# Kernel tuning notes

Measured on AMD Instinct MI355X. Metric: run time of the kernel, lower is better.

The kernel has to match this reference:

```python
"""Hybrid bidirectional encoder layer (DeepNorm post-LN, Griffin-style gated parallel branches).

Inputs:  x   (BATCH, SEQ, D_MODEL) float32 residual stream
         mem (BATCH, 256, D_MODEL) float32 memory tokens
         plus learned parameters (per-layer tensors carry a leading DEPTH axis).
Output:  (BATCH, SEQ, D_MODEL)

Per layer:
  token-mixing sublayer  h <- LN(alpha*h + W_o( sum_i sigmoid(h W_g_i + b_g_i) * (branch_i W_br_i) ))
     branch A: differential attention (8 heads, 2 softmax maps per head, learned lambda)
     branch B: windowed GQA (8 q heads / 2 kv heads, |i-j|<=128, learned per-head sink logit)
     branch C: cross-attention into 256 memory tokens (4 heads)
     A and B add the shared T5 relative-position bias to their logits.
  channel sublayer       h <- LN(alpha*h + ConvGEGLU(h)) with a centred depthwise conv (width 3).
"""
import math
import jax, jax.numpy as jnp
from jax import lax
import numpy as np

D_MODEL = 2048
BATCH = 4
SEQ = 2048
DEPTH = 1

N_MEM = 256
HEAD_DIM = D_MODEL // 16
BRANCH_W = D_MODEL // 2
N_BRANCH = 3
DIFF_HEADS = 8
DIFF_QK = HEAD_DIM // 2
DIFF_V = HEAD_DIM
WIN_HEADS = 8
WIN_KV_HEADS = 2
WIN_DIM = HEAD_DIM
WINDOW = 128
BLOCK = 128
MEM_HEADS = 4
MEM_DIM = BRANCH_W // MEM_HEADS
SEG_DIFF_Q = DIFF_HEADS * 2 * DIFF_QK
SEG_DIFF_K = DIFF_HEADS * 2 * DIFF_QK
SEG_DIFF_V = DIFF_HEADS * DIFF_V
SEG_WIN_Q = WIN_HEADS * WIN_DIM
SEG_WIN_K = WIN_KV_HEADS * WIN_DIM
SEG_WIN_V = WIN_KV_HEADS * WIN_DIM
SEG_MEM_Q = MEM_HEADS * MEM_DIM
SEGMENTS = (SEG_DIFF_Q, SEG_DIFF_K, SEG_DIFF_V, SEG_WIN_Q, SEG_WIN_K, SEG_WIN_V, SEG_MEM_Q)
IN_W = SEG_DIFF_Q + SEG_DIFF_K + SEG_DIFF_V + SEG_WIN_Q + SEG_WIN_K + SEG_WIN_V + SEG_MEM_Q
D_FF = 5504
CONV_W = 3
REL_BUCKETS = 32
REL_MAX_DIST = 128
REL_HEADS = DIFF_HEADS + WIN_HEADS
ALPHA = (2 * DEPTH) ** 0.25
BETA = (8 * DEPTH) ** -0.25
LN_EPS = 1e-5
NEG = -1e30


def layer_norm(x, g, b):
    xf = x.astype(jnp.float32)
    mu = jnp.mean(xf, axis=-1, keepdims=True)
    var = jnp.mean(jnp.square(xf - mu), axis=-1, keepdims=True)
    return ((xf - mu) * lax.rsqrt(var + LN_EPS) * g.astype(jnp.float32) + b.astype(jnp.float32)).astype(x.dtype)


def rms_norm(x, g):
    xf = x.astype(jnp.float32)
    ms = jnp.mean(jnp.square(xf), axis=-1, keepdims=True)
    return (xf * lax.rsqrt(ms + LN_EPS) * g.astype(jnp.float32)).astype(x.dtype)


def t5_bucket(rel):
    """Bidirectional T5 bucket of rel = key_pos - query_pos (int32 array)."""
    half = REL_BUCKETS // 2
    max_exact = half // 2
    ret = jnp.where(rel > 0, half, 0)
    n = jnp.abs(rel)
    nf = jnp.maximum(n, 1).astype(jnp.float32)
    large = max_exact + (jnp.log(nf / max_exact) / math.log(REL_MAX_DIST / max_exact)
                         * (half - max_exact)).astype(jnp.int32)
    large = jnp.minimum(large, half - 1)
    return ret + jnp.where(n < max_exact, n, large)


def diff_attention(q, k, v, lq1, lk1, lq2, lk2, subln_g, rel_table, lambda_init):
    """q, k: (B,S,H,2,DIFF_QK); v: (B,S,H,DIFF_V) -> (B,S,H*DIFF_V). Dense, swept in query blocks."""
    B, S = q.shape[0], q.shape[1]
    nblk = S // BLOCK
    lam = (jnp.exp(jnp.sum(lq1.astype(jnp.float32) * lk1.astype(jnp.float32)))
           - jnp.exp(jnp.sum(lq2.astype(jnp.float32) * lk2.astype(jnp.float32))) + lambda_init)
    scale = DIFF_QK ** -0.5
    table = rel_table[:, :DIFF_HEADS].astype(jnp.float32)
    kpos = jnp.arange(S)

    def one_block(i):
        qb = lax.dynamic_slice_in_dim(q, i * BLOCK, BLOCK, axis=1)
        qpos = i * BLOCK + jnp.arange(BLOCK)
        bias = jnp.transpose(table[t5_bucket(kpos[None, :] - qpos[:, None])], (2, 0, 1))
        s = jnp.einsum('bqhcd,bkhcd->bhcqk', qb, k).astype(jnp.float32) * scale + bias[None, :, None]
        p = jax.nn.softmax(s, axis=-1)
        a = p[:, :, 0] - lam * p[:, :, 1]
        return jnp.einsum('bhqk,bkhd->bqhd', a.astype(v.dtype), v)

    o = lax.map(one_block, jnp.arange(nblk))
    o = jnp.transpose(o, (1, 0, 2, 3, 4)).reshape(B, S, DIFF_HEADS, DIFF_V)
    o = rms_norm(o, subln_g) * (1.0 - lambda_init)
    return o.reshape(B, S, DIFF_HEADS * DIFF_V)


def windowed_gqa(q, k, v, sink, rel_table):
    """q: (B,S,HQ,dh); k, v: (B,S,HKV,dh) -> (B,S,HQ*dh). Banded blocks, |q-k| <= WINDOW, sink logit."""
    B, S = q.shape[0], q.shape[1]
    nblk = S // BLOCK
    G = WIN_HEADS // WIN_KV_HEADS
    scale = WIN_DIM ** -0.5
    qb = q.reshape(B, nblk, BLOCK, WIN_KV_HEADS, G, WIN_DIM)

    def band(t):
        tp = jnp.pad(t, ((0, 0), (WINDOW, WINDOW), (0, 0), (0, 0)))
        tb = tp.reshape(B, nblk + 2, BLOCK, WIN_KV_HEADS, WIN_DIM)
        return jnp.concatenate([tb[:, :-2], tb[:, 1:-1], tb[:, 2:]], axis=2)

    kb, vb = band(k), band(v)
    blk = jnp.arange(nblk)[:, None] * BLOCK
    qpos = blk + jnp.arange(BLOCK)[None, :]
    kpos = blk - WINDOW + jnp.arange(3 * BLOCK)[None, :]
    rel = kpos[:, None, :] - qpos[:, :, None]
    valid = (jnp.abs(rel) <= WINDOW) & (kpos[:, None, :] >= 0) & (kpos[:, None, :] < S)
    bias = rel_table[:, DIFF_HEADS:].astype(jnp.float32)[t5_bucket(rel)]
    bias = jnp.transpose(bias.reshape(nblk, BLOCK, 3 * BLOCK, WIN_KV_HEADS, G), (3, 4, 0, 1, 2))
    s = jnp.einsum('bnqhgd,bnkhd->bhgnqk', qb, kb).astype(jnp.float32) * scale + bias[None]
    s = jnp.where(valid, s, NEG)
    sk = sink.astype(jnp.float32).reshape(WIN_KV_HEADS, G)[None, :, :, None, None, None]
    m = jnp.maximum(jnp.max(s, axis=-1, keepdims=True), sk)
    p = jnp.exp(s - m)
    p = p / (jnp.sum(p, axis=-1, keepdims=True) + jnp.exp(sk - m))
    o = jnp.einsum('bhgnqk,bnkhd->bnqhgd', p.astype(v.dtype), vb)
    return o.reshape(B, S, WIN_HEADS * WIN_DIM)


def memory_attention(q, mk, mv):
    """q: (B,S,MH,MD); mk, mv: (B,N_MEM,MH,MD) -> (B,S,MH*MD)."""
    B, S = q.shape[0], q.shape[1]
    s = jnp.einsum('bqhd,bkhd->bhqk', q, mk).astype(jnp.float32) * (MEM_DIM ** -0.5)
    p = jax.nn.softmax(s, axis=-1)
    o = jnp.einsum('bhqk,bkhd->bqhd', p.astype(mv.dtype), mv)
    return o.reshape(B, S, MEM_HEADS * MEM_DIM)


def conv_ffn(h, w_up, conv_w, conv_b, w_down):
    """Up-projection -> centred depthwise conv (width 3) over positions -> GEGLU -> down-projection."""
    u = h @ w_up
    up = jnp.pad(u, ((0, 0), (1, 1), (0, 0)))
    u = up[:, :-2] * conv_w[0] + up[:, 1:-1] * conv_w[1] + up[:, 2:] * conv_w[2] + conv_b
    val, gate = jnp.split(u, 2, axis=-1)
    return (jax.nn.gelu(gate) * val) @ w_down


def setup_inputs(seed: int = 0) -> dict:
    key = jax.random.key(seed)
    ks = jax.random.split(key, 26)
    f32 = jnp.float32
    nrm = lambda k, shape: jax.random.normal(k, shape, f32)
    D = D_MODEL
    col_scale = jnp.concatenate([
        jnp.full((SEG_DIFF_Q + SEG_DIFF_K,), 1.0, f32),
        jnp.full((SEG_DIFF_V,), BETA, f32),
        jnp.full((SEG_WIN_Q + SEG_WIN_K,), 1.0, f32),
        jnp.full((SEG_WIN_V,), BETA, f32),
        jnp.full((SEG_MEM_Q,), 1.0, f32)]) * (D ** -0.5)
    mem_scale = jnp.concatenate([jnp.full((BRANCH_W,), 1.0, f32), jnp.full((BRANCH_W,), BETA, f32)]) * (D ** -0.5)
    return {
        "x": nrm(ks[0], (BATCH, SEQ, D)),
        "mem": nrm(ks[1], (BATCH, N_MEM, D)),
        "ln_in_g": 1.0 + 0.02 * nrm(ks[2], (D,)),
        "ln_in_b": 0.02 * nrm(ks[3], (D,)),
        "rel_table": 0.2 * nrm(ks[4], (REL_BUCKETS, REL_HEADS)),
        "w_in": nrm(ks[5], (DEPTH, D, IN_W)) * col_scale,
        "w_mem_kv": nrm(ks[6], (DEPTH, D, 2 * BRANCH_W)) * mem_scale,
        "diff_lq1": 0.1 * nrm(ks[7], (DEPTH, DIFF_QK)),
        "diff_lk1": 0.1 * nrm(ks[8], (DEPTH, DIFF_QK)),
        "diff_lq2": 0.1 * nrm(ks[9], (DEPTH, DIFF_QK)),
        "diff_lk2": 0.1 * nrm(ks[10], (DEPTH, DIFF_QK)),
        "diff_subln_g": 1.0 + 0.02 * nrm(ks[11], (DEPTH, DIFF_V)),
        "win_sink": 0.5 * nrm(ks[12], (DEPTH, WIN_HEADS)),
        "w_gate": nrm(ks[13], (DEPTH, D, N_BRANCH * D)) * (D ** -0.5),
        "b_gate": 0.02 * nrm(ks[14], (DEPTH, N_BRANCH * D)),
        "w_branch": nrm(ks[15], (DEPTH, N_BRANCH, BRANCH_W, D)) * (BRANCH_W ** -0.5),
        "w_o": nrm(ks[16], (DEPTH, D, D)) * (BETA * D ** -0.5),
        "ln1_g": 1.0 + 0.02 * nrm(ks[17], (DEPTH, D)),
        "ln1_b": 0.02 * nrm(ks[18], (DEPTH, D)),
        "w_up": nrm(ks[19], (DEPTH, D, 2 * D_FF)) * (D ** -0.5),
        "conv_w": nrm(ks[20], (DEPTH, CONV_W, 2 * D_FF)) * (CONV_W ** -0.5),
        "conv_b": 0.02 * nrm(ks[21], (DEPTH, 2 * D_FF)),
        "w_down": nrm(ks[22], (DEPTH, D_FF, D)) * (BETA * D_FF ** -0.5),
        "ln2_g": 1.0 + 0.02 * nrm(ks[23], (DEPTH, D)),
        "ln2_b": 0.02 * nrm(ks[24], (DEPTH, D)),
    }


def reference(x, mem, ln_in_g, ln_in_b, rel_table, w_in, w_mem_kv, diff_lq1, diff_lk1, diff_lq2,
              diff_lk2, diff_subln_g, win_sink, w_gate, b_gate, w_branch, w_o, ln1_g, ln1_b,
              w_up, conv_w, conv_b, w_down, ln2_g, ln2_b):
    B, S, _ = x.shape
    NM = mem.shape[1]
    split_points = np.cumsum(SEGMENTS)[:-1].tolist()
    h = layer_norm(x, ln_in_g, ln_in_b)
    for l in range(DEPTH):
        lambda_init = 0.8 - 0.6 * math.exp(-0.3 * l)
        proj = h @ w_in[l]
        dq, dk, dv, wq, wk, wv, mq = jnp.split(proj, split_points, axis=-1)
        a = diff_attention(dq.reshape(B, S, DIFF_HEADS, 2, DIFF_QK),
                           dk.reshape(B, S, DIFF_HEADS, 2, DIFF_QK),
                           dv.reshape(B, S, DIFF_HEADS, DIFF_V),
                           diff_lq1[l], diff_lk1[l], diff_lq2[l], diff_lk2[l], diff_subln_g[l],
                           rel_table, lambda_init)
        b = windowed_gqa(wq.reshape(B, S, WIN_HEADS, WIN_DIM),
                         wk.reshape(B, S, WIN_KV_HEADS, WIN_DIM),
                         wv.reshape(B, S, WIN_KV_HEADS, WIN_DIM),
                         win_sink[l], rel_table)
        mk, mv = jnp.split(mem @ w_mem_kv[l], 2, axis=-1)
        c = memory_attention(mq.reshape(B, S, MEM_HEADS, MEM_DIM),
                             mk.reshape(B, NM, MEM_HEADS, MEM_DIM),
                             mv.reshape(B, NM, MEM_HEADS, MEM_DIM))
        branches = jnp.stack([a, b, c], axis=2)
        widened = jnp.einsum('bsnc,ncd->bsnd', branches, w_branch[l])
        gates = jax.nn.sigmoid(h @ w_gate[l] + b_gate[l]).reshape(B, S, N_BRANCH, D_MODEL)
        mix = jnp.sum(gates * widened, axis=2) @ w_o[l]
        h = layer_norm(ALPHA * h + mix, ln1_g[l], ln1_b[l])
        ffn = conv_ffn(h, w_up[l], conv_w[l], conv_b[l], w_down[l])
        h = layer_norm(ALPHA * h + ffn, ln2_g[l], ln2_b[l])
    return h
```

## Files before the change

kernel.hip:

```cpp
#include <hip/hip_runtime.h>
#include <cstdio>
#include <cstdint>
#include <cmath>
namespace pg8 {
#define PG8_LAS __attribute__((address_space(3)))
typedef unsigned short bf16_t;
typedef short bf16x8 __attribute__((ext_vector_type(8)));
typedef float f32x4 __attribute__((ext_vector_type(4)));
typedef float f32x2 __attribute__((ext_vector_type(2)));
typedef unsigned u32x4 __attribute__((ext_vector_type(4)));
typedef unsigned u32x2 __attribute__((ext_vector_type(2)));
constexpr int BM = 256, BK = 64, HALF = 128, HTB = HALF * BK * 2  , STAGE_BYTES = 8 * HTB, NXCD = 8, WGM = 8;

__host__ __device__ __forceinline__ int lds_byte(int r, int c) { const int st = (r >> 4) * 2 + (c >> 5), rr = r & 15, cc = c & 31, ob = rr * 64 + cc * 2; return st * 1024 + (ob ^ (((ob >> 9) & 1) << 5)); }
__host__ __device__ __forceinline__ void stage_rc(int b, int& R, int& C) { const int st = b / 1024, sb = b % 1024, swz = sb ^ (((sb >> 9) & 1) << 5); R = (st >> 1) * 16 + swz / 64; C = (st & 1) * 32 + (swz % 64) / 2; }
__host__ __device__ __forceinline__ int perm32(int rho) { const int n = rho >> 4, i = rho & 15; return 8 * (i >> 2) + 4 * n + (i & 3); }

struct Unit { int pm, pn; };
struct Gemm { const bf16_t* A; const bf16_t* Bt; int lda, ldb, M, N, K; };

struct StaticOrder {
    int nM, nN, nwg, G, c;
    __host__ __device__ void init(int M, int N, int G_, int c_) { nM = M / BM; nN = N / BM; nwg = nM * nN; G = G_; c = c_; }
    __host__ __device__ bool next(int i, Unit& u) const {
        const long L = (long)i * G + c; if (L >= nwg) return false;
        int wgid = (int)L; { const int q = nwg / NXCD, r = nwg % NXCD, xcd = wgid % NXCD, off = wgid / NXCD; wgid = (xcd < r ? xcd * (q + 1) : r * (q + 1) + (xcd - r) * q) + off; }
        const int nig = WGM * nN, gid = wgid / nig, fm = gid * WGM, gsz = (nM - fm) < WGM ? (nM - fm) : WGM;
        u.pm = fm + ((wgid % nig) % gsz); u.pn = (wgid % nig) / gsz; return true;
    }
};

__device__ __forceinline__ unsigned cvt_pk_bf16(float lo, float hi) { unsigned r; asm volatile("v_cvt_pk_bf16_f32 %0, %1, %2" : "=v"(r) : "v"(lo), "v"(hi)); return r; }
__device__ __forceinline__ float bf_lo(unsigned w) { return __uint_as_float(w << 16); }
__device__ __forceinline__ float bf_hi(unsigned w) { return __uint_as_float(w & 0xffff0000u); }
__device__ __forceinline__ float sigmoidf_(float z) { return __builtin_amdgcn_rcpf(1.0f + __builtin_amdgcn_exp2f(-1.4426950408889634f * z)); }

struct EpiBf16 {
    static constexpr bool PERM = true;
    bf16_t* O; int ldc; const float* bias; int act;
    __device__ __forceinline__ void operator()(const f32x4 (&acc)[2][2][4][2], const Unit& u, int wr, int wc, int fr, int fq) const {
        const int row0 = u.pm * BM + wr * 64 + fr; const int col0 = u.pn * BM + wc * 32 + 8 * fq;
        f32x4 bv[2][2];
#pragma unroll
        for (int bj = 0; bj < 2; ++bj)
#pragma unroll
            for (int n = 0; n < 2; ++n) bv[bj][n] = bias ? *(const f32x4*)(bias + col0 + bj * HALF + 4 * n) : (f32x4){0.f, 0.f, 0.f, 0.f};
#pragma unroll
        for (int ai = 0; ai < 2; ++ai)
#pragma unroll
            for (int m = 0; m < 4; ++m) { bf16_t* rowp = O + (size_t)(row0 + ai * HALF + m * 16) * ldc + col0;
#pragma unroll
                for (int bj = 0; bj < 2; ++bj) { f32x4 v0 = acc[ai][bj][m][0] + bv[bj][0], v1 = acc[ai][bj][m][1] + bv[bj][1];
                    if (act == 2) {
#pragma unroll
                        for (int e = 0; e < 4; ++e) { v0[e] = sigmoidf_(v0[e]); v1[e] = sigmoidf_(v1[e]); } }
                    u32x4 w; w.x = cvt_pk_bf16(v0[0], v0[1]); w.y = cvt_pk_bf16(v0[2], v0[3]); w.z = cvt_pk_bf16(v1[0], v1[1]); w.w = cvt_pk_bf16(v1[2], v1[3]);
                    *(u32x4*)(rowp + bj * HALF) = w; } }
    }
};

struct EpiGate {
    static constexpr bool PERM = false;
    const bf16_t* G; int ldg; float* P; int ldp; bf16_t* O; int ldo; int mode;
    __device__ __forceinline__ void operator()(const f32x4 (&acc)[2][2][4][2], const Unit& u, int wr, int wc, int fr, int fq) const {
        const int row0 = u.pm * BM + wr * 64 + fr, col0 = u.pn * BM + wc * 32 + 4 * fq;
#pragma unroll
        for (int ai = 0; ai < 2; ++ai)
#pragma unroll
            for (int m = 0; m < 4; ++m) { const size_t row = (size_t)(row0 + ai * HALF + m * 16);
#pragma unroll
                for (int bj = 0; bj < 2; ++bj)
#pragma unroll
                    for (int n = 0; n < 2; ++n) { const int col = col0 + bj * HALF + n * 16;
                        const u32x2 gw = *(const u32x2*)(G + row * ldg + col);
                        f32x4 g; g[0] = bf_lo(gw.x); g[1] = bf_hi(gw.x); g[2] = bf_lo(gw.y); g[3] = bf_hi(gw.y);
                        f32x4 v = acc[ai][bj][m][n] * g;
                        if (mode != 0) v += *(const f32x4*)(P + row * ldp + col);
                        if (mode != 2) *(f32x4*)(P + row * ldp + col) = v;
                        else { u32x2 w; w.x = cvt_pk_bf16(v[0], v[1]); w.y = cvt_pk_bf16(v[2], v[3]); *(u32x2*)(O + row * ldo + col) = w; } } }
    }
};

struct EpiResid {
    static constexpr bool PERM = false;
    float* C; int ldc; float alpha;
    __device__ __forceinline__ void operator()(const f32x4 (&acc)[2][2][4][2], const Unit& u, int wr, int wc, int fr, int fq) const {
        const int row0 = u.pm * BM + wr * 64 + fr, col0 = u.pn * BM + wc * 32 + 4 * fq;
#pragma unroll
        for (int ai = 0; ai < 2; ++ai)
#pragma unroll
            for (int m = 0; m < 4; ++m) { float* rowp = C + (size_t)(row0 + ai * HALF + m * 16) * ldc + col0;
#pragma unroll
                for (int bj = 0; bj < 2; ++bj)
#pragma unroll
                    for (int n = 0; n < 2; ++n) { f32x4* p = (f32x4*)(rowp + bj * HALF + n * 16); *p = *p * alpha + acc[ai][bj][m][n]; } }
    }
};

template <class Epi, class Sched, bool ALIGN_EPI = true>
__device__ __forceinline__ void gemm_phase(PG8_LAS unsigned char* lds, const Gemm g, const Sched& S, const Epi& E) {
    const int tid = threadIdx.x, wid = __builtin_amdgcn_readfirstlane(tid >> 6), lane = tid & 63, wr = wid >> 2, wc = wid & 3, fr = lane & 15, fq = lane >> 4;
    const int K = g.K, nt = K / BK;
    unsigned voffA[2], voffB[2];
#pragma unroll
    for (int i = 0; i < 2; ++i) { int R, C; stage_rc(tid * 16 + i * 8192, R, C); const int Rb = Epi::PERM ? ((R & ~31) + perm32(R & 31)) : R;
        voffA[i] = (unsigned)(R * g.lda + C) * 2u; voffB[i] = (unsigned)(Rb * g.ldb + C) * 2u; }
    const size_t kstep = (size_t)(BK * 2);
    const size_t hA = (size_t)HALF * g.lda * 2, hB = (size_t)HALF * g.ldb * 2;
    const size_t tA = 2 * hA, tB = 2 * hB;
    const unsigned ldsw = (unsigned)wid * 1024u;
    const int aoff = lds_byte(wr * 64 + fr, fq * 8), boff = lds_byte(wc * 32 + fr, fq * 8);
#define PG8_SA(b, h) (((b) * 2 + (h)) * HTB)
#define PG8_SB(b, h) ((4 + (b) * 2 + (h)) * HTB)
#define PG8_STAGE(bufoff, gbase, voff) do { _Pragma("unroll") for (int _i = 0; _i < 2; ++_i) \
        __builtin_amdgcn_global_load_lds((const unsigned*)((const char*)(gbase) + (voff)[_i]), (PG8_LAS unsigned*)(lds + (bufoff) + ldsw + _i * 8192), 16, 0, 0); } while (0)
#define PG8_LDA(dst, b, h) do { _Pragma("unroll") for (int m = 0; m < 4; ++m) _Pragma("unroll") for (int k = 0; k < 2; ++k) dst[m][k] = *(const PG8_LAS bf16x8*)(lds + PG8_SA(b, h) + aoff + m * 2048 + k * 1024); } while (0)
#define PG8_LDB(dst, b, h) do { _Pragma("unroll") for (int n = 0; n < 2; ++n) _Pragma("unroll") for (int k = 0; k < 2; ++k) dst[n][k] = *(const PG8_LAS bf16x8*)(lds + PG8_SB(b, h) + boff + n * 2048 + k * 1024); } while (0)
#define PG8_MMA(ai, bj, At, Bt) do { __builtin_amdgcn_s_setprio(1); _Pragma("unroll") for (int m = 0; m < 4; ++m) _Pragma("unroll") for (int n = 0; n < 2; ++n) _Pragma("unroll") for (int k = 0; k < 2; ++k) \
        acc[ai][bj][m][n] = __builtin_amdgcn_mfma_f32_16x16x32_bf16(Bt[n][k], At[m][k], acc[ai][bj][m][n], 0, 0, 0); __builtin_amdgcn_s_setprio(0); } while (0)
#define PG8_WAIT_V(n) asm volatile("s_waitcnt vmcnt(" #n ")" ::: "memory")
#define PG8_WAIT_L(n) asm volatile("s_waitcnt lgkmcnt(" #n ")" ::: "memory")
#define PG8_BAR __builtin_amdgcn_s_barrier()
#define PG8_SCHED __builtin_amdgcn_sched_barrier(0)
    Unit cur, nxt; int ui = 0;
    if (!S.next(0, cur)) return;
    f32x4 acc[2][2][4][2];
#pragma unroll
    for (int a = 0; a < 2; ++a)
#pragma unroll
        for (int b = 0; b < 2; ++b)
#pragma unroll
            for (int m = 0; m < 4; ++m)
#pragma unroll
                for (int n = 0; n < 2; ++n) acc[a][b][m][n] = (f32x4){0.f, 0.f, 0.f, 0.f};
    bf16x8 At[4][2], B0[2][2], B1[2][2];
    const char* cA = (const char*)g.A + (size_t)cur.pm * tA; const char* cB = (const char*)g.Bt + (size_t)cur.pn * tB;
    PG8_STAGE(PG8_SB(0, 0), cB, voffB); PG8_STAGE(PG8_SB(0, 1), cB + hB, voffB); PG8_STAGE(PG8_SA(0, 0), cA, voffA); PG8_STAGE(PG8_SA(0, 1), cA + hA, voffA);
    if (wr == 1) PG8_BAR;
    PG8_WAIT_V(2); PG8_BAR;
    PG8_STAGE(PG8_SB(1, 0), cB + kstep, voffB); PG8_STAGE(PG8_SA(1, 0), cA + kstep, voffA); PG8_STAGE(PG8_SB(1, 1), cB + hB + kstep, voffB);
    PG8_WAIT_V(6); PG8_BAR;
    for (;;) {
        const bool has_next = S.next(ui + 1, nxt);
        const char* nA = has_next ? (const char*)g.A + (size_t)nxt.pm * tA : cA; const char* nB = has_next ? (const char*)g.Bt + (size_t)nxt.pn * tB : cB;
        for (int t = 0; t < nt; t += 2) {
            const bool last = (t == nt - 2);
            const char* a1 = cA + (size_t)(t + 1) * kstep;
            const char* a2 = last ? nA : cA + (size_t)(t + 2) * kstep; const char* b2 = last ? nB : cB + (size_t)(t + 2) * kstep;
            const char* a3 = a2 + kstep; const char* b3 = b2 + kstep;
            PG8_LDB(B0, 0, 0); PG8_LDB(B1, 0, 1); PG8_SCHED; PG8_LDA(At, 0, 0); PG8_STAGE(PG8_SA(1, 1), a1 + hA, voffA);
            PG8_WAIT_V(8); PG8_WAIT_L(0); PG8_BAR; PG8_MMA(0, 0, At, B0); PG8_MMA(0, 1, At, B1); PG8_BAR; PG8_SCHED;
            PG8_LDA(At, 0, 1); PG8_STAGE(PG8_SB(0, 0), b2, voffB); PG8_STAGE(PG8_SB(0, 1), b2 + hB, voffB); PG8_STAGE(PG8_SA(0, 0), a2, voffA);
            PG8_WAIT_V(8); PG8_WAIT_L(0); PG8_BAR; PG8_MMA(1, 0, At, B0); PG8_MMA(1, 1, At, B1); PG8_BAR; PG8_SCHED;
            PG8_LDB(B0, 1, 0); PG8_LDB(B1, 1, 1); PG8_SCHED; PG8_LDA(At, 1, 0); PG8_STAGE(PG8_SA(0, 1), a2 + hA, voffA);
            PG8_WAIT_V(8); PG8_WAIT_L(0); PG8_BAR; PG8_MMA(0, 0, At, B0); PG8_MMA(0, 1, At, B1); PG8_BAR; PG8_SCHED;
            PG8_LDA(At, 1, 1); PG8_STAGE(PG8_SB(1, 0), b3, voffB); PG8_STAGE(PG8_SB(1, 1), b3 + hB, voffB); PG8_STAGE(PG8_SA(1, 0), a3, voffA);
            PG8_WAIT_V(8); PG8_WAIT_L(0); PG8_BAR; PG8_MMA(1, 0, At, B0); PG8_MMA(1, 1, At, B1); PG8_BAR; PG8_SCHED;
        }
        if constexpr (ALIGN_EPI) { if (wr == 0) PG8_BAR; }
        E(acc, cur, wr, wc, fr, fq);
        if (!has_next) break;
#pragma unroll
        for (int a = 0; a < 2; ++a)
#pragma unroll
            for (int b = 0; b < 2; ++b)
#pragma unroll
                for (int m = 0; m < 4; ++m)
#pragma unroll
                    for (int n = 0; n < 2; ++n) acc[a][b][m][n] = (f32x4){0.f, 0.f, 0.f, 0.f};
        cur = nxt; cA = nA; cB = nB; ++ui;
        if constexpr (ALIGN_EPI) { if (wr == 1) PG8_BAR; }
    }
    PG8_WAIT_V(0);
    if constexpr (!ALIGN_EPI) { if (wr == 0) PG8_BAR; }
    PG8_BAR;
#undef PG8_SA
#undef PG8_SB
#undef PG8_STAGE
#undef PG8_LDA
#undef PG8_LDB
#undef PG8_MMA
#undef PG8_WAIT_V
#undef PG8_WAIT_L
#undef PG8_BAR
#undef PG8_SCHED
}
}
namespace att {
#define ATT_LAS __attribute__((address_space(3)))
typedef unsigned short bf16_t;
typedef short bf16x8 __attribute__((ext_vector_type(8)));
typedef short s16x4 __attribute__((ext_vector_type(4)));
typedef float f32x16 __attribute__((ext_vector_type(16)));
typedef unsigned u32x4 __attribute__((ext_vector_type(4)));
typedef unsigned u32x2 __attribute__((ext_vector_type(2)));
constexpr float LOG2E = 1.4426950408889634f;
constexpr float NEGBIG = -1e30f;
constexpr int VROW = 136;
constexpr int BIAS_OFF = 60 * 1024;
constexpr int BIAS_STRIDE = 1040;

__device__ __forceinline__ unsigned pk_bf16(float lo, float hi) { unsigned r; asm volatile("v_cvt_pk_bf16_f32 %0, %1, %2" : "=v"(r) : "v"(lo), "v"(hi)); return r; }

__device__ __forceinline__ int t5_bucket(int rel) {
    const int n = rel < 0 ? -rel : rel; const int ret = rel > 0 ? 16 : 0;
    const float nf = (float)(n < 1 ? 1 : n);
    int large = 8 + (int)(logf(nf / 8.0f) / 2.7725887222397811f * 8.0f);
    large = large < 15 ? large : 15;
    return ret + (n < 8 ? n : large);
}
__device__ __forceinline__ void fill_bias(ATT_LAS unsigned char* lds, int t, const float* rel_table, int col) {
    ATT_LAS float* tab = (ATT_LAS float*)(lds + BIAS_OFF + t * BIAS_STRIDE);
    for (int i = threadIdx.x; i < 257; i += 512) tab[i] = rel_table[t5_bucket(i - 128) * 16 + col] * LOG2E;
}

struct Desc {
    const bf16_t* Qw; int ldq;
    const bf16_t* K;  int ldk;
    const bf16_t* Vt; int ldv;
    bf16_t* Ow; int ldo;
    int qpos0;
    int kt0, kt1;
    int btab;
    float sc2;
    float sink2;
    float lam;
    const float* subg;
// ... 256 lines not shown
#pragma unroll
    for (int j = 0; j < 4; ++j) { const int n = (lane >> 3) + 8 * j; const LAS float* s = scr + (8 * c) * 33 + n;
        v4u o; o.x = pk2(s[0 * 33], s[1 * 33]); o.y = pk2(s[2 * 33], s[3 * 33]); o.z = pk2(s[4 * 33], s[5 * 33]); o.w = pk2(s[6 * 33], s[7 * 33]);
        *(GAS v4u*)(WT + (size_t)(n0 + n) * K + k0 + 8 * c) = o; }
    LDS_WAIT(); asm volatile("" ::: "memory");
}
__device__ __forceinline__ void ln_row(const float* xrow, const float* g, const float* b, float* orow, bf16* brow, int lane) {
    const GAS f32x4* xr = (const GAS f32x4*)xrow + lane;
    f32x4 v[8]; float s = 0.f;
#pragma unroll
    for (int j = 0; j < 8; ++j) { v[j] = xr[64 * j]; s += (v[j].x + v[j].y) + (v[j].z + v[j].w); }
    const float mean = wave_sum(s) * (1.f / D); float s2 = 0.f;
#pragma unroll
    for (int j = 0; j < 8; ++j) { v[j] = v[j] - mean; s2 += (v[j].x * v[j].x + v[j].y * v[j].y) + (v[j].z * v[j].z + v[j].w * v[j].w); }
    const float rstd = 1.f / sqrtf(wave_sum(s2) * (1.f / D) + LN_EPS);
#pragma unroll
    for (int j = 0; j < 8; ++j) {
        const f32x4 gg = ((const GAS f32x4*)g)[lane + 64 * j], bb = ((const GAS f32x4*)b)[lane + 64 * j];
        const f32x4 y = v[j] * rstd * gg + bb;
        if (orow) ((GAS f32x4*)orow)[lane + 64 * j] = y;
        if (brow) ((GAS v2u*)brow)[lane + 64 * j] = (v2u){pk2(y.x, y.y), pk2(y.z, y.w)};
    }
}
__device__ __forceinline__ float gelu_tanh(float x) {
    const float z = 1.5957691216057308f * (x + 0.044715f * x * x * x);
    return x * __builtin_amdgcn_rcpf(1.0f + __builtin_amdgcn_exp2f(-1.4426950408889634f * z));
}
struct Args { const float* in[25]; float* out; unsigned char* ws; int ph_lo, ph_hi; };
enum { I_X = 0, I_MEM, I_LNG, I_LNB, I_REL, I_WIN, I_WMEM, I_LQ1, I_LK1, I_LQ2, I_LK2, I_SUBG, I_SINK, I_WGATE, I_BGATE, I_WBR, I_WO, I_LN1G, I_LN1B, I_WUP, I_CONVW, I_CONVB, I_WDOWN, I_LN2G, I_LN2B };

__global__ void __launch_bounds__(NWAVES * 64, 2) mega_fwd(Args args) {
    extern __shared__ __attribute__((aligned(16))) unsigned char lds_raw[];
    LAS unsigned char* lds = (LAS unsigned char*)lds_raw;
    volatile LAS unsigned* MISC = (volatile LAS unsigned*)(lds + MISC_OFF);
    const int tid = threadIdx.x, lane = tid & 63, wave = __builtin_amdgcn_readfirstlane(tid >> 6);
    const int G = gridDim.x, bx = blockIdx.x;
    const int vcu = (G % 8 == 0) ? (bx % 8) * (G / 8) + bx / 8 : bx;
    unsigned char* ws = args.ws;
    for (int u = tid; u < (LDS_BYTES - LDSCTL_OFF) / 4; u += NWAVES * 64) ((LAS unsigned*)(lds + LDSCTL_OFF))[u] = 0u;
    __syncthreads();
    XcdBarrier bar; bar.bar = (unsigned*)(ws + WS_CTL) + CW_BAR; bar.x = 0; bar.st = nullptr;
    if (N_LAUNCHES == 1) bar = xcd_barrier_post((unsigned*)(ws + WS_CTL) + CW_BAR, MISC + 8);
#define GRID_BAR() do { if (N_LAUNCHES == 1) xcd_barrier(bar); } while (0)
    const int lo = args.ph_lo, hi = args.ph_hi;
#define IN(k) (lo <= (k) && (k) < hi)
    float* out = args.out;
    bf16* const Wbr_t = (bf16*)(ws + WS_WBR); bf16* const Wo_t = (bf16*)(ws + WS_WO); bf16* const WinQK_t = (bf16*)(ws + WS_WINQK); bf16* const WinV_t = (bf16*)(ws + WS_WINV);
    bf16* const Wgate_t = (bf16*)(ws + WS_WGATE); bf16* const Wmem_t = (bf16*)(ws + WS_WMEM); bf16* const H0b = (bf16*)(ws + WS_H0B); bf16* const MEMb = (bf16*)(ws + WS_MEMB);
    bf16* const QKP = (bf16*)(ws + WS_QKP); bf16* const VT = (bf16*)(ws + WS_VT); bf16* const MK = (bf16*)(ws + WS_MK); bf16* const MVT = (bf16*)(ws + WS_MVT);
    bf16* const GATES = (bf16*)(ws + WS_GATES); bf16* const BR = (bf16*)(ws + WS_BR); float* const PART = (float*)(ws + WS_PART); bf16* const MIXED = (bf16*)(ws + WS_MIXED);
    bf16* const H1b = (bf16*)(ws + WS_H1B); bf16* const Wup_t = (bf16*)(ws + WS_WUP); bf16* const Wdown_t = (bf16*)(ws + WS_WDOWN); bf16* const U = (bf16*)(ws + WS_U); bf16* const ACT = (bf16*)(ws + WS_ACT);
    const int gw = vcu * NWAVES + wave, NGW = G * NWAVES;
    LAS float* scr = (LAS float*)(lds + wave * 16384);
#define TJOB(src, ldw, K, ncols, dst) { const int n_ = ((K) / 64) * ((ncols) / 32); if (r < n_) { transpose_item((src), (ldw), (K), (ncols), (dst), scr, r, lane); continue; } r -= n_; }

    if (IN(0)) {
        const float* w_in = args.in[I_WIN];
        constexpr int I1 = 32 * 32, I2 = 32 * 8;
        constexpr int NIT = 5 * I1 + 2 * I2 + 32 * (NG / 32) + 32 * 64 + 3 * (16 * 64) + 32 * 64;
        for (int it = gw; it < NIT; it += NGW) {
            int r = it;
            TJOB(w_in + 0, IN_W, 2048, 1024, WinQK_t + (size_t)C_DQ * 2048)
            TJOB(w_in + 1024, IN_W, 2048, 1024, WinQK_t + (size_t)C_DK * 2048)
            TJOB(w_in + 2048, IN_W, 2048, 1024, WinV_t)
            TJOB(w_in + 3072, IN_W, 2048, 1024, WinQK_t + (size_t)C_WQ * 2048)
            TJOB(w_in + 4096, IN_W, 2048, 256, WinQK_t + (size_t)C_WK * 2048)
            TJOB(w_in + 4352, IN_W, 2048, 256, WinV_t + (size_t)1024 * 2048)
            TJOB(w_in + 4608, IN_W, 2048, 1024, WinQK_t + (size_t)C_MQ * 2048)
            TJOB(args.in[I_WGATE], NG, 2048, NG, Wgate_t)
            TJOB(args.in[I_WMEM], 2048, 2048, 2048, Wmem_t)
            TJOB(args.in[I_WBR], 2048, 1024, 2048, Wbr_t)
            TJOB(args.in[I_WBR] + (size_t)1024 * 2048, 2048, 1024, 2048, Wbr_t + (size_t)2048 * 1024)
            TJOB(args.in[I_WBR] + (size_t)2 * 1024 * 2048, 2048, 1024, 2048, Wbr_t + (size_t)2 * 2048 * 1024)
            TJOB(args.in[I_WO], 2048, 2048, 2048, Wo_t)
        }
        for (int m = gw; m < T; m += NGW) ln_row(args.in[I_X] + (size_t)m * D, args.in[I_LNG], args.in[I_LNB], out + (size_t)m * D, H0b + (size_t)m * D, lane);
        for (int m = gw; m < TM; m += NGW) { const GAS f32x4* xr = (const GAS f32x4*)(args.in[I_MEM] + (size_t)m * D) + lane; GAS v2u* o = (GAS v2u*)(MEMb + (size_t)m * D) + lane;
#pragma unroll
            for (int j = 0; j < 8; ++j) { const f32x4 v = xr[64 * j]; o[64 * j] = (v2u){pk2(v.x, v.y), pk2(v.z, v.w)}; } }
        if (IN(1)) GRID_BAR();
    }

    if (IN(1)) {
        for (int j = 0; j < 5; ++j) {
            pg8::Gemm g; pg8::EpiBf16 E; E.bias = nullptr; E.act = 0;
            if (j == 0)      { g = pg8::Gemm{H0b, WinQK_t, 2048, 2048, T, NQK, 2048}; E.O = QKP; E.ldc = NQK; }
            else if (j == 1) { g = pg8::Gemm{H0b, Wgate_t, 2048, 2048, T, NG, 2048}; E.O = GATES; E.ldc = NG; E.bias = args.in[I_BGATE]; E.act = 2; }
            else if (j == 2) { g = pg8::Gemm{WinV_t, H0b, 2048, 2048, NV, T, 2048}; E.O = VT; E.ldc = T; }
            else if (j == 3) { g = pg8::Gemm{MEMb, Wmem_t, 2048, 2048, TM, 1024, 2048}; E.O = MK; E.ldc = 1024; }
            else             { g = pg8::Gemm{Wmem_t + (size_t)1024 * 2048, MEMb, 2048, 2048, 1024, TM, 2048}; E.O = MVT; E.ldc = TM; }
            pg8::StaticOrder S; S.init(g.M, g.N, G, bx);
            pg8::gemm_phase<pg8::EpiBf16, pg8::StaticOrder>(lds, g, S, E);
        }
        if (IN(2)) GRID_BAR();
    }

    if (IN(2)) {
        const float* rel_table = args.in[I_REL];
        float lam;
        { const float s1 = wave_sum(args.in[I_LQ1][lane] * args.in[I_LK1][lane]), s2 = wave_sum(args.in[I_LQ2][lane] * args.in[I_LK2][lane]); lam = expf(s1) - expf(s2) + 0.2f; }
        for (int u = vcu; u < 256; u += G) {
            const int b = u >> 6, h = (u >> 3) & 7, qb = u & 7;
            att::fill_bias(lds, 0, rel_table, h); __syncthreads();
            att::Desc d; const size_t row0 = (size_t)b * SEQ + qb * 256 + wave * 32;
            d.Qw = QKP + row0 * NQK + C_DQ + h * 128; d.ldq = NQK; d.K = QKP + (size_t)b * SEQ * NQK + C_DK + h * 128; d.ldk = NQK;
            d.Vt = VT + (size_t)(h * 128) * T + (size_t)b * SEQ; d.ldv = T; d.Ow = BR + row0 * NBR + h * 128; d.ldo = NBR;
            d.qpos0 = qb * 256 + wave * 32; d.kt0 = 0; d.kt1 = SEQ / 64; d.btab = 0; d.sc2 = 0.125f * att::LOG2E; d.sink2 = 0.f; d.lam = lam; d.subg = args.in[I_SUBG];
            att::attn_unit<2, 64, true, false, true>(lds, d);
        }
        for (int u = vcu; u < 256; u += G) {
            const int b = u >> 6, kvh = (u >> 5) & 1, qb = (u >> 1) & 15, pair = u & 1; const int qh = kvh * 4 + pair * 2 + (wave >> 2), qsub = wave & 3;
            att::fill_bias(lds, 0, rel_table, 8 + kvh * 4 + pair * 2); att::fill_bias(lds, 1, rel_table, 8 + kvh * 4 + pair * 2 + 1); __syncthreads();
            att::Desc d; const size_t row0 = (size_t)b * SEQ + qb * 128 + qsub * 32;
            d.Qw = QKP + row0 * NQK + C_WQ + qh * 128; d.ldq = NQK; d.K = QKP + (size_t)b * SEQ * NQK + C_WK + kvh * 128; d.ldk = NQK;
            d.Vt = VT + (size_t)(1024 + kvh * 128) * T + (size_t)b * SEQ; d.ldv = T; d.Ow = BR + row0 * NBR + 1024 + qh * 128; d.ldo = NBR;
            d.qpos0 = qb * 128 + qsub * 32; d.kt0 = (2 * qb - 2) < 0 ? 0 : (2 * qb - 2); d.kt1 = (2 * qb + 4) > SEQ / 64 ? SEQ / 64 : (2 * qb + 4);
            d.btab = wave >> 2; d.sc2 = 0.08838834764831845f * att::LOG2E; d.sink2 = args.in[I_SINK][qh] * att::LOG2E; d.lam = 0.f; d.subg = nullptr;
            att::attn_unit<1, 128, true, true, false>(lds, d);
        }
        for (int u = vcu; u < 256; u += G) {
            const int b = u >> 6, h = (u >> 4) & 3, qb = (u >> 1) & 7, half = u & 1;
            att::Desc d; const size_t row0 = (size_t)b * SEQ + qb * 256 + wave * 32;
            d.Qw = QKP + row0 * NQK + C_MQ + h * 256; d.ldq = NQK; d.K = MK + (size_t)(b * NMEM) * 1024 + h * 256; d.ldk = 1024;
            d.Vt = MVT + (size_t)(h * 256 + half * 128) * TM + b * NMEM; d.ldv = TM; d.Ow = BR + row0 * NBR + 2048 + h * 256 + half * 128; d.ldo = NBR;
            d.qpos0 = 0; d.kt0 = 0; d.kt1 = NMEM / 64; d.btab = 0; d.sc2 = 0.0625f * att::LOG2E; d.sink2 = 0.f; d.lam = 0.f; d.subg = nullptr;
            att::attn_unit<1, 256, false, false, false>(lds, d);
        }
        if (IN(3)) GRID_BAR();
    }

    if (IN(3)) {
        for (int i = 0; i < 3; ++i) {
            pg8::Gemm g{BR + i * 1024, Wbr_t + (size_t)i * 2048 * 1024, NBR, 1024, T, D, 1024};
            pg8::EpiGate E{GATES + i * 2048, NG, PART, D, MIXED, D, i};
            pg8::StaticOrder S; S.init(T, D, G, bx);
            pg8::gemm_phase<pg8::EpiGate, pg8::StaticOrder>(lds, g, S, E);
        }
        if (IN(4)) GRID_BAR();
    }

    if (IN(4)) {
        pg8::Gemm g{MIXED, Wo_t, 2048, 2048, T, D, 2048}; pg8::EpiResid E{out, D, ALPHA};
        pg8::StaticOrder S; S.init(T, D, G, bx);
        pg8::gemm_phase<pg8::EpiResid, pg8::StaticOrder>(lds, g, S, E);
        if (IN(5)) GRID_BAR();
    }

    if (IN(5)) {
        for (int m = gw; m < T; m += NGW) ln_row(out + (size_t)m * D, args.in[I_LN1G], args.in[I_LN1B], out + (size_t)m * D, H1b + (size_t)m * D, lane);
        constexpr int NIT = 32 * (NUP / 32) + (DFF / 64) * 64;
        for (int it = gw; it < NIT; it += NGW) {
            int r = it;
            TJOB(args.in[I_WUP], NUP, 2048, NUP, Wup_t)
            TJOB(args.in[I_WDOWN], 2048, DFF, 2048, Wdown_t)
        }
        if (IN(6)) GRID_BAR();
    }

    if (IN(6)) {
        pg8::Gemm g{H1b, Wup_t, 2048, 2048, T, NUP, 2048}; pg8::EpiBf16 E; E.O = U; E.ldc = NUP; E.bias = nullptr; E.act = 0;
        pg8::StaticOrder S; S.init(T, NUP, G, bx);
        pg8::gemm_phase<pg8::EpiBf16, pg8::StaticOrder>(lds, g, S, E);
        if (IN(7)) GRID_BAR();
    }

    if (IN(7)) {
        const float* cw = args.in[I_CONVW]; const float* cb = args.in[I_CONVB];
        constexpr int NCH = DFF / 8, RUN = 16, NITEM = (T / RUN) * NCH;
        for (int item = bx * (NWAVES * 64) + tid; item < NITEM; item += G * NWAVES * 64) {
            const int tr = item / NCH, c = item % NCH, t0 = tr * RUN, n0 = c * 8;
            float w0[16], w1[16], w2[16], bb[16];
#pragma unroll
            for (int e = 0; e < 8; ++e) { w0[e] = cw[n0 + e]; w1[e] = cw[NUP + n0 + e]; w2[e] = cw[2 * NUP + n0 + e]; bb[e] = cb[n0 + e];
                w0[8 + e] = cw[DFF + n0 + e]; w1[8 + e] = cw[NUP + DFF + n0 + e]; w2[8 + e] = cw[2 * NUP + DFF + n0 + e]; bb[8 + e] = cb[DFF + n0 + e]; }
            float prev[16], cur[16], nxt[16];
#define LDROW(dst, t) do { const v4u a_ = *(const GAS v4u*)(U + (size_t)(t) * NUP + n0), b_ = *(const GAS v4u*)(U + (size_t)(t) * NUP + DFF + n0); \
                dst[0] = bflo(a_.x); dst[1] = bfhi(a_.x); dst[2] = bflo(a_.y); dst[3] = bfhi(a_.y); dst[4] = bflo(a_.z); dst[5] = bfhi(a_.z); dst[6] = bflo(a_.w); dst[7] = bfhi(a_.w); \
                dst[8] = bflo(b_.x); dst[9] = bfhi(b_.x); dst[10] = bflo(b_.y); dst[11] = bfhi(b_.y); dst[12] = bflo(b_.z); dst[13] = bfhi(b_.z); dst[14] = bflo(b_.w); dst[15] = bfhi(b_.w); } while (0)
            if ((t0 % SEQ) != 0) LDROW(prev, t0 - 1); else {
#pragma unroll
                for (int e = 0; e < 16; ++e) prev[e] = 0.f; }
            LDROW(cur, t0);
            for (int tt = 0; tt < RUN; ++tt) {
                const int t = t0 + tt;
                if ((t % SEQ) != SEQ - 1) LDROW(nxt, t + 1); else {
#pragma unroll
                    for (int e = 0; e < 16; ++e) nxt[e] = 0.f; }
                float o[8];
#pragma unroll
                for (int e = 0; e < 8; ++e) { const float val = prev[e] * w0[e] + cur[e] * w1[e] + nxt[e] * w2[e] + bb[e];
                    const float gt = prev[8 + e] * w0[8 + e] + cur[8 + e] * w1[8 + e] + nxt[8 + e] * w2[8 + e] + bb[8 + e]; o[e] = gelu_tanh(gt) * val; }
                *(GAS v4u*)(ACT + (size_t)t * DFF + n0) = (v4u){pk2(o[0], o[1]), pk2(o[2], o[3]), pk2(o[4], o[5]), pk2(o[6], o[7])};
#pragma unroll
                for (int e = 0; e < 16; ++e) { prev[e] = cur[e]; cur[e] = nxt[e]; }
            }
#undef LDROW
        }
        if (IN(8)) GRID_BAR();
    }

    if (IN(8)) {
        pg8::Gemm g{ACT, Wdown_t, DFF, DFF, T, D, DFF}; pg8::EpiResid E{out, D, ALPHA};
        pg8::StaticOrder S; S.init(T, D, G, bx);
        pg8::gemm_phase<pg8::EpiResid, pg8::StaticOrder>(lds, g, S, E);
        if (IN(9)) GRID_BAR();
    }

    if (IN(9)) {
        for (int m = gw; m < T; m += NGW) ln_row(out + (size_t)m * D, args.in[I_LN2G], args.in[I_LN2B], out + (size_t)m * D, nullptr, lane);
    }
#undef IN
#undef TJOB
#undef GRID_BAR
}

extern "C" void kernel_launch(void* const* d_in, const int* in_sizes, int n_in, void* d_out, int out_size, void* d_ws, size_t ws_size, hipStream_t stream) {
    static int grid = 0;
    if (grid == 0) {
        if (n_in != 25 || in_sizes[0] != T * D || out_size != T * D || ws_size < WS_END) { fprintf(stderr, "kernel_launch: unexpected shapes (n_in %d, in0 %d, out %d, ws %zu < %zu)\n", n_in, n_in > 0 ? in_sizes[0] : -1, out_size, ws_size, (size_t)WS_END); grid = -1; return; }
        int dev = 0, cus = 0, per_cu = 0;
        if (hipGetDevice(&dev) != hipSuccess || hipDeviceGetAttribute(&cus, hipDeviceAttributeMultiprocessorCount, dev) != hipSuccess) { fprintf(stderr, "kernel_launch: device query failed\n"); grid = -1; return; }
        if (hipFuncSetAttribute((const void*)mega_fwd, hipFuncAttributeMaxDynamicSharedMemorySize, LDS_BYTES) != hipSuccess) { fprintf(stderr, "kernel_launch: hipFuncSetAttribute failed\n"); grid = -1; return; }
        if (hipOccupancyMaxActiveBlocksPerMultiprocessor(&per_cu, (const void*)mega_fwd, NWAVES * 64, LDS_BYTES) != hipSuccess || per_cu < 1)
            fprintf(stderr, "kernel_launch: note: occupancy query reports %d workgroups per CU\n", per_cu);
        (void)hipGetLastError();
        grid = cus;
    }
    if (grid < 0) return;
    if (hipMemsetAsync((char*)d_ws + WS_CTL, 0, CTL_ZERO_BYTES, stream) != hipSuccess) { fprintf(stderr, "kernel_launch: memset failed\n"); return; }
    Args a{};
    for (int i = 0; i < 25; ++i) a.in[i] = (const float*)d_in[i];
    a.out = (float*)d_out; a.ws = (unsigned char*)d_ws;
    if (N_LAUNCHES == 1) { a.ph_lo = 0; a.ph_hi = N_PHASES; hipLaunchKernelGGL(mega_fwd, dim3(grid), dim3(NWAVES * 64), LDS_BYTES, stream, a); }
    else for (int li = 0; li < N_PHASES; ++li) { a.ph_lo = li; a.ph_hi = li + 1; hipLaunchKernelGGL(mega_fwd, dim3(grid), dim3(NWAVES * 64), LDS_BYTES, stream, a); }
    const hipError_t le = hipPeekAtLastError();
    if (le != hipSuccess) fprintf(stderr, "kernel_launch: launch failed: %s\n", hipGetErrorName(le));
}
```

Baseline: 1.659 ms.

## Merge phase-1 projection GEMMs into one grouped persistent tile schedule

Phase 1 used to run five projection GEMMs one after another: gates, QK, V transposed, memory K and memory V transposed. Each had its own tile loop and a partial wave at the tail. These are replaced by one grouped GEMM pass. A MultiOrder scheduler assigns tiles across all five jobs, and per-job pointer and epilogue selectors pick the right operands and outputs. This is meant to cut the idle tail waves between the small GEMMs and keep the cross-tile prefetch running across job boundaries. The cost is extra per-tile selection logic and possibly more register pressure in the shared gemm_phase template.

Result: faster. 1.538 ms (-7.3%).

```diff
diff --git a/kernel.hip b/kernel.hip
--- a/kernel.hip
+++ b/kernel.hip
@@ -16,7 +16,7 @@
 __host__ __device__ __forceinline__ void stage_rc(int b, int& R, int& C) { const int st = b / 1024, sb = b % 1024, swz = sb ^ (((sb >> 9) & 1) << 5); R = (st >> 1) * 16 + swz / 64; C = (st & 1) * 32 + (swz % 64) / 2; }
 __host__ __device__ __forceinline__ int perm32(int rho) { const int n = rho >> 4, i = rho & 15; return 8 * (i >> 2) + 4 * n + (i & 3); }
 
-struct Unit { int pm, pn; };
+struct Unit { int pm, pn, job; };
 struct Gemm { const bf16_t* A; const bf16_t* Bt; int lda, ldb, M, N, K; };
 
 struct StaticOrder {
@@ -26,7 +26,21 @@
         const long L = (long)i * G + c; if (L >= nwg) return false;
         int wgid = (int)L; { const int q = nwg / NXCD, r = nwg % NXCD, xcd = wgid % NXCD, off = wgid / NXCD; wgid = (xcd < r ? xcd * (q + 1) : r * (q + 1) + (xcd - r) * q) + off; }
         const int nig = WGM * nN, gid = wgid / nig, fm = gid * WGM, gsz = (nM - fm) < WGM ? (nM - fm) : WGM;
-        u.pm = fm + ((wgid % nig) % gsz); u.pn = (wgid % nig) / gsz; return true;
+        u.pm = fm + ((wgid % nig) % gsz); u.pn = (wgid % nig) / gsz; u.job = 0; return true;
+    }
+};
+struct MultiOrder {
+    int nM0, nN0, nM1, nN1, nM2, nN2, nM3, nN3, nM4, nN4, total, G, c;
+    __host__ __device__ bool next(int i, Unit& u) const {
+        const long L = (long)i * G + c; if (L >= total) return false;
+        int wgid = (int)L; { const int q = total / NXCD, r = total % NXCD, xcd = wgid % NXCD, off = wgid / NXCD; wgid = (xcd < r ? xcd * (q + 1) : r * (q + 1) + (xcd - r) * q) + off; }
+        int j = 0, m_ = nM0, n_ = nN0;
+        if (wgid >= m_ * n_) { wgid -= m_ * n_; j = 1; m_ = nM1; n_ = nN1;
+            if (wgid >= m_ * n_) { wgid -= m_ * n_; j = 2; m_ = nM2; n_ = nN2;
+                if (wgid >= m_ * n_) { wgid -= m_ * n_; j = 3; m_ = nM3; n_ = nN3;
+                    if (wgid >= m_ * n_) { wgid -= m_ * n_; j = 4; m_ = nM4; n_ = nN4; } } } }
+        const int nig = WGM * n_, gid = wgid / nig, fm = gid * WGM, gsz = (m_ - fm) < WGM ? (m_ - fm) : WGM;
+        u.pm = fm + ((wgid % nig) % gsz); u.pn = (wgid % nig) / gsz; u.job = j; return true;
     }
 };
 
@@ -56,6 +70,19 @@
                         for (int e = 0; e < 4; ++e) { v0[e] = sigmoidf_(v0[e]); v1[e] = sigmoidf_(v1[e]); } }
                     u32x4 w; w.x = cvt_pk_bf16(v0[0], v0[1]); w.y = cvt_pk_bf16(v0[2], v0[3]); w.z = cvt_pk_bf16(v1[0], v1[1]); w.w = cvt_pk_bf16(v1[2], v1[3]);
                     *(u32x4*)(rowp + bj * HALF) = w; } }
+    }
+};
+
+struct EpiBf16Multi {
+    static constexpr bool PERM = true;
+    EpiBf16 e0, e1, e2, e3, e4;
+    __device__ __forceinline__ void operator()(const f32x4 (&acc)[2][2][4][2], const Unit& u, int wr, int wc, int fr, int fq) const {
+        const int j = u.job; EpiBf16 x;
+        x.O = j == 1 ? e1.O : j == 2 ? e2.O : j == 3 ? e3.O : j == 4 ? e4.O : e0.O;
+        x.ldc = j == 1 ? e1.ldc : j == 2 ? e2.ldc : j == 3 ? e3.ldc : j == 4 ? e4.ldc : e0.ldc;
+        x.bias = j == 1 ? e1.bias : j == 2 ? e2.bias : j == 3 ? e3.bias : j == 4 ? e4.bias : e0.bias;
+        x.act = j == 1 ? e1.act : j == 2 ? e2.act : j == 3 ? e3.act : j == 4 ? e4.act : e0.act;
+        x(acc, u, wr, wc, fr, fq);
     }
 };
 
@@ -97,8 +124,17 @@
     }
 };
 
-template <class Epi, class Sched, bool ALIGN_EPI = true>
-__device__ __forceinline__ void gemm_phase(PG8_LAS unsigned char* lds, const Gemm g, const Sched& S, const Epi& E) {
+struct SinglePtrs { const bf16_t* A; const bf16_t* Bt;
+    __device__ __forceinline__ void bases(const Unit& u, size_t tA, size_t tB, const char*& a, const char*& b) const { a = (const char*)A + (size_t)u.pm * tA; b = (const char*)Bt + (size_t)u.pn * tB; } };
+struct MultiPtrs { const bf16_t *A0, *B0, *A1, *B1, *A2, *B2, *A3, *B3, *A4, *B4;
+    __device__ __forceinline__ void bases(const Unit& u, size_t tA, size_t tB, const char*& a, const char*& b) const {
+        const int j = u.job;
+        const bf16_t* pa = j == 1 ? A1 : j == 2 ? A2 : j == 3 ? A3 : j == 4 ? A4 : A0;
+        const bf16_t* pb = j == 1 ? B1 : j == 2 ? B2 : j == 3 ? B3 : j == 4 ? B4 : B0;
+        a = (const char*)pa + (size_t)u.pm * tA; b = (const char*)pb + (size_t)u.pn * tB; } };
+
+template <class Epi, class Sched, class Ptrs, bool ALIGN_EPI = true>
+__device__ __forceinline__ void gemm_phase(PG8_LAS unsigned char* lds, const Gemm g, const Sched& S, const Ptrs& P, const Epi& E) {
     const int tid = threadIdx.x, wid = __builtin_amdgcn_readfirstlane(tid >> 6), lane = tid & 63, wr = wid >> 2, wc = wid & 3, fr = lane & 15, fq = lane >> 4;
     const int K = g.K, nt = K / BK;
     unsigned voffA[2], voffB[2];
@@ -134,7 +170,7 @@
 #pragma unroll
                 for (int n = 0; n < 2; ++n) acc[a][b][m][n] = (f32x4){0.f, 0.f, 0.f, 0.f};
     bf16x8 At[4][2], B0[2][2], B1[2][2];
-    const char* cA = (const char*)g.A + (size_t)cur.pm * tA; const char* cB = (const char*)g.Bt + (size_t)cur.pn * tB;
+    const char* cA; const char* cB; P.bases(cur, tA, tB, cA, cB);
     PG8_STAGE(PG8_SB(0, 0), cB, voffB); PG8_STAGE(PG8_SB(0, 1), cB + hB, voffB); PG8_STAGE(PG8_SA(0, 0), cA, voffA); PG8_STAGE(PG8_SA(0, 1), cA + hA, voffA);
     if (wr == 1) PG8_BAR;
     PG8_WAIT_V(2); PG8_BAR;
@@ -142,7 +178,7 @@
     PG8_WAIT_V(6); PG8_BAR;
     for (;;) {
         const bool has_next = S.next(ui + 1, nxt);
-        const char* nA = has_next ? (const char*)g.A + (size_t)nxt.pm * tA : cA; const char* nB = has_next ? (const char*)g.Bt + (size_t)nxt.pn * tB : cB;
+        const char* nA = cA; const char* nB = cB; if (has_next) P.bases(nxt, tA, tB, nA, nB);
         for (int t = 0; t < nt; t += 2) {
             const bool last = (t == nt - 2);
             const char* a1 = cA + (size_t)(t + 1) * kstep;
@@ -565,16 +601,17 @@
     }
 
     if (IN(1)) {
-        for (int j = 0; j < 5; ++j) {
-            pg8::Gemm g; pg8::EpiBf16 E; E.bias = nullptr; E.act = 0;
-            if (j == 0)      { g = pg8::Gemm{H0b, WinQK_t, 2048, 2048, T, NQK, 2048}; E.O = QKP; E.ldc = NQK; }
-            else if (j == 1) { g = pg8::Gemm{H0b, Wgate_t, 2048, 2048, T, NG, 2048}; E.O = GATES; E.ldc = NG; E.bias = args.in[I_BGATE]; E.act = 2; }
-            else if (j == 2) { g = pg8::Gemm{WinV_t, H0b, 2048, 2048, NV, T, 2048}; E.O = VT; E.ldc = T; }
-            else if (j == 3) { g = pg8::Gemm{MEMb, Wmem_t, 2048, 2048, TM, 1024, 2048}; E.O = MK; E.ldc = 1024; }
-            else             { g = pg8::Gemm{Wmem_t + (size_t)1024 * 2048, MEMb, 2048, 2048, 1024, TM, 2048}; E.O = MVT; E.ldc = TM; }
-            pg8::StaticOrder S; S.init(g.M, g.N, G, bx);
-            pg8::gemm_phase<pg8::EpiBf16, pg8::StaticOrder>(lds, g, S, E);
-        }
+        pg8::Gemm g{nullptr, nullptr, 2048, 2048, 0, 0, 2048};
+        pg8::MultiOrder S; S.G = G; S.c = bx;
+        S.nM0 = T / 256;  S.nN0 = NG / 256;
+        S.nM1 = T / 256;  S.nN1 = NQK / 256;
+        S.nM2 = NV / 256; S.nN2 = T / 256;
+        S.nM3 = TM / 256; S.nN3 = 1024 / 256;
+        S.nM4 = 1024 / 256; S.nN4 = TM / 256;
+        S.total = S.nM0 * S.nN0 + S.nM1 * S.nN1 + S.nM2 * S.nN2 + S.nM3 * S.nN3 + S.nM4 * S.nN4;
+        pg8::MultiPtrs P{H0b, Wgate_t, H0b, WinQK_t, WinV_t, H0b, MEMb, Wmem_t, Wmem_t + (size_t)1024 * 2048, MEMb};
+        pg8::EpiBf16Multi E{pg8::EpiBf16{GATES, NG, args.in[I_BGATE], 2}, pg8::EpiBf16{QKP, NQK, nullptr, 0}, pg8::EpiBf16{VT, T, nullptr, 0}, pg8::EpiBf16{MK, 1024, nullptr, 0}, pg8::EpiBf16{MVT, TM, nullptr, 0}};
+        pg8::gemm_phase<pg8::EpiBf16Multi, pg8::MultiOrder, pg8::MultiPtrs>(lds, g, S, P, E);
         if (IN(2)) GRID_BAR();
     }
 
@@ -616,16 +653,16 @@
         for (int i = 0; i < 3; ++i) {
             pg8::Gemm g{BR + i * 1024, Wbr_t + (size_t)i * 2048 * 1024, NBR, 1024, T, D, 1024};
             pg8::EpiGate E{GATES + i * 2048, NG, PART, D, MIXED, D, i};
-            pg8::StaticOrder S; S.init(T, D, G, bx);
-            pg8::gemm_phase<pg8::EpiGate, pg8::StaticOrder>(lds, g, S, E);
+            pg8::StaticOrder S; S.init(T, D, G, bx); pg8::SinglePtrs P{g.A, g.Bt};
+            pg8::gemm_phase<pg8::EpiGate, pg8::StaticOrder, pg8::SinglePtrs>(lds, g, S, P, E);
         }
         if (IN(4)) GRID_BAR();
     }
 
     if (IN(4)) {
         pg8::Gemm g{MIXED, Wo_t, 2048, 2048, T, D, 2048}; pg8::EpiResid E{out, D, ALPHA};
-        pg8::StaticOrder S; S.init(T, D, G, bx);
-        pg8::gemm_phase<pg8::EpiResid, pg8::StaticOrder>(lds, g, S, E);
+        pg8::StaticOrder S; S.init(T, D, G, bx); pg8::SinglePtrs P{g.A, g.Bt};
+        pg8::gemm_phase<pg8::EpiResid, pg8::StaticOrder, pg8::SinglePtrs>(lds, g, S, P, E);
         if (IN(5)) GRID_BAR();
     }
 
@@ -642,8 +679,8 @@
 
     if (IN(6)) {
         pg8::Gemm g{H1b, Wup_t, 2048, 2048, T, NUP, 2048}; pg8::EpiBf16 E; E.O = U; E.ldc = NUP; E.bias = nullptr; E.act = 0;
-        pg8::StaticOrder S; S.init(T, NUP, G, bx);
-        pg8::gemm_phase<pg8::EpiBf16, pg8::StaticOrder>(lds, g, S, E);
+        pg8::StaticOrder S; S.init(T, NUP, G, bx); pg8::SinglePtrs P{g.A, g.Bt};
+        pg8::gemm_phase<pg8::EpiBf16, pg8::StaticOrder, pg8::SinglePtrs>(lds, g, S, P, E);
         if (IN(7)) GRID_BAR();
     }
 
@@ -684,8 +721,8 @@
 
     if (IN(8)) {
         pg8::Gemm g{ACT, Wdown_t, DFF, DFF, T, D, DFF}; pg8::EpiResid E{out, D, ALPHA};
-        pg8::StaticOrder S; S.init(T, D, G, bx);
-        pg8::gemm_phase<pg8::EpiResid, pg8::StaticOrder>(lds, g, S, E);
+        pg8::StaticOrder S; S.init(T, D, G, bx); pg8::SinglePtrs P{g.A, g.Bt};
+        pg8::gemm_phase<pg8::EpiResid, pg8::StaticOrder, pg8::SinglePtrs>(lds, g, S, P, E);
         if (IN(9)) GRID_BAR();
     }
 
```
